# Performance work log

Hardware: AMD Instinct MI355X
Metric: run time of the kernel (lower is better)

## Reference

```python
"""Hybrid bidirectional encoder layer (parallel gated branches + product-key expert retrieval).

Inputs:
  x_prompt (BATCH, SEQ, D_MODEL), x_sample (DEC_BATCH, DEC_SEQ, D_MODEL), plus per-layer weights
  with a leading DEPTH axis (shared by both request groups).
Outputs:
  (y_prompt (BATCH, SEQ, D_MODEL), y_sample (DEC_BATCH, DEC_SEQ, D_MODEL)).

Per layer:
  h = RMSNorm(x); one combined projection h @ w_in -> [q | k | v | glu_a | glu_b | gates]
  branch A: Conformer conv module (GLU -> centred depthwise conv(31) -> LayerNorm -> swish -> pointwise to D_MODEL)
  branch B: dilated sliding-window attention, 3 head groups with (window, dilation) = (128,1),(512,4),(2048,16),
            partial rotary on the first quarter of each head dim; groups combined per head slot by softmax-denominator weights,
            then projected to D_MODEL
  merged = sigmoid(gate_B) * attn + sigmoid(gate_A) * conv; x = x + merged @ w_out
  x = x + PEER(RMSNorm(x))
Final RMSNorm.
"""
import jax, jax.numpy as jnp
from jax import lax
import numpy as np

D_MODEL = 1024
BATCH = 8
SEQ = 8192
DEPTH = 1
DEC_BATCH = 16
DEC_SEQ = 4096

HEAD_DIM = 64
N_GROUPS = 3
HEADS_PER_GROUP = 4
ATTN_WIDTH = N_GROUPS * HEADS_PER_GROUP * HEAD_DIM
ATTN_OUT_WIDTH = HEADS_PER_GROUP * HEAD_DIM
WINDOWS = (128, 512, 2048)
DILATIONS = (1, 4, 16)
ROT_DIM = HEAD_DIM // 4
ROPE_THETA = 500000.0
Q_BLOCK = 128
NEG_INF = -1e30
CONV_WIDTH = 512
CONV_KERNEL = 31
N_BRANCHES = 2
IN_COLS = 3 * ATTN_WIDTH + 2 * CONV_WIDTH + N_BRANCHES * D_MODEL
PEER_HEADS = 8
N_SUBKEYS = 128
N_EXPERTS = N_SUBKEYS * N_SUBKEYS
PEER_KEY_DIM = 256
PEER_TOPK = 16
TOKEN_BLOCK = 128
EPS = 1e-6


def rms_norm(x, g):
    xf = x.astype(jnp.float32)
    y = xf * lax.rsqrt(jnp.mean(xf * xf, axis=-1, keepdims=True) + EPS)
    return (y * g.astype(jnp.float32)).astype(x.dtype)


def partial_rotary(x, pos):
    half = ROT_DIM // 2
    inv = ROPE_THETA ** (-jnp.arange(half, dtype=jnp.float32) * 2.0 / ROT_DIM)
    ang = pos.astype(jnp.float32)[:, None] * inv[None, :]
    cos = jnp.cos(ang)[None, :, None, None, :]
    sin = jnp.sin(ang)[None, :, None, None, :]
    xf = x.astype(jnp.float32)
    x1 = xf[..., :half]
    x2 = xf[..., half:ROT_DIM]
    out = jnp.concatenate([x1 * cos - x2 * sin, x1 * sin + x2 * cos, xf[..., ROT_DIM:]], axis=-1)
    return out.astype(x.dtype)


def dilation_offsets():
    return np.stack([d * np.arange(-(w // (2 * d)), w // (2 * d) + 1)
                     for w, d in zip(WINDOWS, DILATIONS)]).astype(np.int32)


def dilated_attention(q, k, v):
    B, S = q.shape[0], q.shape[1]
    offs = jnp.asarray(dilation_offsets())
    scale = HEAD_DIM ** -0.5
    gather = jax.vmap(lambda t, ix: jnp.take(t, ix, axis=1), in_axes=(2, 0), out_axes=2)

    def block(i):
        start = i * Q_BLOCK
        pos = start + jnp.arange(Q_BLOCK, dtype=jnp.int32)
        idx = pos[None, :, None] + offs[:, None, :]
        valid = (idx >= 0) & (idx < S)
        idxc = jnp.clip(idx, 0, S - 1)
        qb = lax.dynamic_slice_in_dim(q, start, Q_BLOCK, axis=1)
        kb = gather(k, idxc)
        vb = gather(v, idxc)
        s = jnp.einsum('bqghd,bqgjhd->bqghj', qb, kb).astype(jnp.float32) * scale
        mask = jnp.transpose(valid, (1, 0, 2))[None, :, :, None, :]
        s = jnp.where(mask, s, NEG_INF)
        m = jnp.max(s, axis=-1, keepdims=True)
        p = jnp.exp(s - m)
        den = jnp.sum(p, axis=-1)
        o = jnp.einsum('bqghj,bqgjhd->bqghd', p.astype(vb.dtype), vb).astype(jnp.float32) / den[..., None]
        lse = m[..., 0] + jnp.log(den)
        w = jax.nn.softmax(lse, axis=2)
        out = jnp.sum(w[..., None] * o, axis=2)
        return out.astype(q.dtype)

    out = lax.map(block, jnp.arange(S // Q_BLOCK))
    return jnp.transpose(out, (1, 0, 2, 3, 4)).reshape(B, S, ATTN_OUT_WIDTH)


def conv_module(a, b, dw_w, dw_b, ln_g, ln_b, pw_w, pw_b):
    u = a * jax.nn.sigmoid(b)
    u = lax.conv_general_dilated(
        u, dw_w[:, None, :].astype(u.dtype), window_strides=(1,),
        padding=[(CONV_KERNEL // 2, CONV_KERNEL // 2)],
        dimension_numbers=('NWC', 'WIO', 'NWC'),
        feature_group_count=CONV_WIDTH) + dw_b
    uf = u.astype(jnp.float32)
    mu = jnp.mean(uf, axis=-1, keepdims=True)
    var = jnp.mean(jnp.square(uf - mu), axis=-1, keepdims=True)
    un = ((uf - mu) * lax.rsqrt(var + EPS) * ln_g.astype(jnp.float32) + ln_b.astype(jnp.float32)).astype(u.dtype)
    return jax.nn.silu(un) @ pw_w + pw_b


def peer(x, wq, keys, u, v):
    shape = x.shape
    t = x.reshape(-1, D_MODEL)
    n_blocks = t.shape[0] // TOKEN_BLOCK

    def block(xb):
        q = (xb @ wq).reshape(TOKEN_BLOCK, PEER_HEADS, 2, PEER_KEY_DIM // 2)
        s = jnp.einsum('thcd,hckd->thck', q, keys).astype(jnp.float32)
        s_top, i_top = lax.top_k(s, PEER_TOPK)
        cand = (s_top[:, :, 0, :, None] + s_top[:, :, 1, None, :]).reshape(TOKEN_BLOCK, PEER_HEADS, PEER_TOPK * PEER_TOPK)
        cand_id = (i_top[:, :, 0, :, None] * N_SUBKEYS + i_top[:, :, 1, None, :]).reshape(TOKEN_BLOCK, PEER_HEADS, PEER_TOPK * PEER_TOPK)
        best, sel = lax.top_k(cand, PEER_TOPK)
        ids = jnp.take_along_axis(cand_id, sel, axis=-1)
        g = jax.nn.softmax(best, axis=-1)
        u_sel = u[ids]
        v_sel = v[ids]
        act = jax.nn.gelu(jnp.einsum('td,thkd->thk', xb, u_sel).astype(jnp.float32), approximate=False)
        return jnp.einsum('thk,thkd->td', (g * act).astype(xb.dtype), v_sel)

    out = lax.map(block, t.reshape(n_blocks, TOKEN_BLOCK, D_MODEL))
    return out.reshape(shape)


def encoder_layer(x, norm1_g, w_in, b_gate, w_attn_up, conv_dw_w, conv_dw_b, conv_ln_g, conv_ln_b,
                  conv_pw_w, conv_pw_b, w_out, norm2_g, peer_wq, peer_keys, peer_u, peer_v):
    B, S, _ = x.shape
    h = rms_norm(x, norm1_g)
    proj = h @ w_in
    cuts = np.cumsum([ATTN_WIDTH, ATTN_WIDTH, ATTN_WIDTH, CONV_WIDTH, CONV_WIDTH]).tolist()
    q, k, vv, glu_a, glu_b, gates = jnp.split(proj, cuts, axis=-1)
    hs = (B, S, N_GROUPS, HEADS_PER_GROUP, HEAD_DIM)
    pos = jnp.arange(S, dtype=jnp.int32)
    q = partial_rotary(q.reshape(hs), pos)
    k = partial_rotary(k.reshape(hs), pos)
    attn = dilated_attention(q, k, vv.reshape(hs)) @ w_attn_up
    conv = conv_module(glu_a, glu_b, conv_dw_w, conv_dw_b, conv_ln_g, conv_ln_b, conv_pw_w, conv_pw_b)
    g = jax.nn.sigmoid((gates + b_gate).astype(jnp.float32)).astype(x.dtype).reshape(B, S, N_BRANCHES, D_MODEL)
    mixed = g[:, :, 0, :] * attn + g[:, :, 1, :] * conv
    x = x + mixed @ w_out
    x = x + peer(rms_norm(x, norm2_g), peer_wq, peer_keys, peer_u, peer_v)
    return x


def setup_inputs(seed: int = 0) -> dict:
    key = jax.random.key(seed)
    ks = jax.random.split(key, 20)
    f32 = jnp.float32
    nrm = lambda k, shape, s: jax.random.normal(k, shape, f32) * s
    L = DEPTH
    return {
        "x_prompt": nrm(ks[0], (BATCH, SEQ, D_MODEL), 1.0),
        "x_sample": nrm(ks[1], (DEC_BATCH, DEC_SEQ, D_MODEL), 1.0),
        "norm1_g": 1.0 + nrm(ks[2], (L, D_MODEL), 0.02),
        "w_in": nrm(ks[3], (L, D_MODEL, IN_COLS), D_MODEL ** -0.5),
        "b_gate": nrm(ks[4], (L, N_BRANCHES * D_MODEL), 0.02),
        "w_attn_up": nrm(ks[5], (L, ATTN_OUT_WIDTH, D_MODEL), ATTN_OUT_WIDTH ** -0.5),
        "conv_dw_w": nrm(ks[6], (L, CONV_KERNEL, CONV_WIDTH), CONV_KERNEL ** -0.5),
        "conv_dw_b": nrm(ks[7], (L, CONV_WIDTH), 0.02),
        "conv_ln_g": 1.0 + nrm(ks[8], (L, CONV_WIDTH), 0.02),
        "conv_ln_b": nrm(ks[9], (L, CONV_WIDTH), 0.02),
        "conv_pw_w": nrm(ks[10], (L, CONV_WIDTH, D_MODEL), CONV_WIDTH ** -0.5),
        "conv_pw_b": nrm(ks[11], (L, D_MODEL), 0.02),
        "w_out": nrm(ks[12], (L, D_MODEL, D_MODEL), D_MODEL ** -0.5),
        "norm2_g": 1.0 + nrm(ks[13], (L, D_MODEL), 0.02),
        "peer_wq": nrm(ks[14], (L, D_MODEL, PEER_HEADS * PEER_KEY_DIM), D_MODEL ** -0.5),
        "peer_keys": nrm(ks[15], (L, PEER_HEADS, 2, N_SUBKEYS, PEER_KEY_DIM // 2), (PEER_KEY_DIM // 2) ** -0.5),
        "peer_u": nrm(ks[16], (L, N_EXPERTS, D_MODEL), D_MODEL ** -0.5),
        "peer_v": nrm(ks[17], (L, N_EXPERTS, D_MODEL), (PEER_HEADS * PEER_TOPK) ** -0.5),
        "final_g": 1.0 + nrm(ks[18], (D_MODEL,), 0.02),
    }


def reference(x_prompt, x_sample, norm1_g, w_in, b_gate, w_attn_up, conv_dw_w, conv_dw_b, conv_ln_g,
              conv_ln_b, conv_pw_w, conv_pw_b, w_out, norm2_g, peer_wq, peer_keys, peer_u, peer_v, final_g):
    hp = x_prompt
    hsmp = x_sample
    for l in range(DEPTH):
        args = (norm1_g[l], w_in[l], b_gate[l], w_attn_up[l], conv_dw_w[l], conv_dw_b[l], conv_ln_g[l],
                conv_ln_b[l], conv_pw_w[l], conv_pw_b[l], w_out[l], norm2_g[l], peer_wq[l], peer_keys[l],
                peer_u[l], peer_v[l])
        hp = encoder_layer(hp, *args)
        hsmp = encoder_layer(hsmp, *args)
    y_prompt = rms_norm(hp, final_g)
    y_sample = rms_norm(hsmp, final_g)
    return (y_prompt, y_sample)
```

## Files before the change

### kernel.hip

```cpp
#include <hip/hip_runtime.h>
#include <hip/hip_cooperative_groups.h>
#include <cstdio>
#include <cmath>
#include <cstring>
namespace cg = cooperative_groups;

#define DI __device__ __forceinline__
typedef unsigned short bf16_t;
typedef short bf16x8 __attribute__((ext_vector_type(8)));
typedef short s16x4 __attribute__((ext_vector_type(4)));
typedef float f32x16 __attribute__((ext_vector_type(16)));
typedef __bf16 bf16v2 __attribute__((ext_vector_type(2)));
typedef float f32v2 __attribute__((ext_vector_type(2)));
typedef unsigned u32x4 __attribute__((ext_vector_type(4)));
typedef unsigned u32x2 __attribute__((ext_vector_type(2)));
#define SB_() __builtin_amdgcn_sched_barrier(0)
#define MFMA(a, b, c) __builtin_amdgcn_mfma_f32_32x32x16_bf16((a), (b), (c), 0, 0, 0)

constexpr int T_TOK = 131072;
constexpr int DM = 1024;
constexpr int NPANEL = T_TOK / 128;
constexpr int IN_COLS = 5376;
constexpr int N_EXP = 16384;

// ... 105 lines not shown
  const int aoff = (wm * 64 + (lane & 31)) * LDT + (lane >> 5) * 8;
  const int boff = (wn * 64 + (lane & 31)) * LDT + (lane >> 5) * 8;
  u32x4 ra0[4], rb0[4], ra1[4], rb1[4];
  gemm_ldg(ga, gb, lda, ldb, 0, ra0, rb0);
  gemm_ldg(ga, gb, lda, ldb, 64, ra1, rb1);
  __syncthreads();
  gemm_sts(sA, sB, r0, c0, ra0, rb0);
  __syncthreads();
  const int nk = K >> 6;
#pragma unroll 1
  for (int kt = 0; kt < nk; kt += 2) {
    if (kt + 2 < nk) gemm_ldg(ga, gb, lda, ldb, (kt + 2) * 64, ra0, rb0);
    gemm_mma(sA + aoff, sB + boff, acc);
    gemm_sts(sA + 128 * LDT, sB + 128 * LDT, r0, c0, ra1, rb1);
    __syncthreads();
    if (kt + 3 < nk) gemm_ldg(ga, gb, lda, ldb, (kt + 3) * 64, ra1, rb1);
    gemm_mma(sA + 128 * LDT + aoff, sB + 128 * LDT + boff, acc);
    if (kt + 2 < nk) gemm_sts(sA, sB, r0, c0, ra0, rb0);
    __syncthreads();
  }
}
DI void gemm_tile_s(const bf16_t* __restrict__ A, int lda, const bf16_t* __restrict__ B, int ldb, int K,
                    f32x16 (&acc)[2][2], char* smem) {
  const int tid = threadIdx.x, lane = tid & 63, w = tid >> 6, wm = w >> 1, wn = w & 1;
  bf16_t* sA = (bf16_t*)smem;
  bf16_t* sB = sA + 2 * 128 * LDT;
  const int r0 = tid >> 3, c0 = tid & 7;
  const bf16_t* ga = A + (size_t)r0 * lda + c0 * 8;
  const bf16_t* gb = B + (size_t)r0 * ldb + c0 * 8;
  const int aoff = (wm * 64 + (lane & 31)) * LDT + (lane >> 5) * 8;
  const int boff = (wn * 64 + (lane & 31)) * LDT + (lane >> 5) * 8;
  u32x4 ra[4], rb[4];
  gemm_ldg(ga, gb, lda, ldb, 0, ra, rb);
  __syncthreads();
  gemm_sts(sA, sB, r0, c0, ra, rb);
  __syncthreads();
  const int nk = K >> 6;
#pragma unroll 1
  for (int kt = 0; kt < nk; ++kt) {
    const int cur = kt & 1;
    if (kt + 1 < nk) gemm_ldg(ga, gb, lda, ldb, (kt + 1) * 64, ra, rb);
    gemm_mma(sA + cur * 128 * LDT + aoff, sB + cur * 128 * LDT + boff, acc);
    if (kt + 1 < nk) gemm_sts(sA + (cur ^ 1) * 128 * LDT, sB + (cur ^ 1) * 128 * LDT, r0, c0, ra, rb);
    __syncthreads();
  }
}
DI void zero_acc(f32x16 (&acc)[2][2]) {
#pragma unroll
  for (int a = 0; a < 2; ++a)
#pragma unroll
    for (int b = 0; b < 2; ++b)
#pragma unroll
      for (int i = 0; i < 16; ++i) acc[a][b][i] = 0.f;
}
DI void acc_to_lds(const f32x16 (&acc)[2][2], float* sC) {
  const int tid = threadIdx.x, lane = tid & 63, w = tid >> 6, wm = w >> 1, wn = w & 1, h = lane >> 5;
#pragma unroll
  for (int mi = 0; mi < 2; ++mi)
#pragma unroll
    for (int ni = 0; ni < 2; ++ni)
#pragma unroll
      for (int i = 0; i < 16; ++i)
        sC[(wm * 64 + mi * 32 + crow(i, h)) * LDC + wn * 64 + ni * 32 + (lane & 31)] = acc[mi][ni][i];
  __syncthreads();
}
DI void ld8(const float* s, float (&v)[8]) {
  float4 a = *(const float4*)s, b = *(const float4*)(s + 4);
  v[0] = a.x; v[1] = a.y; v[2] = a.z; v[3] = a.w; v[4] = b.x; v[5] = b.y; v[6] = b.z; v[7] = b.w;
}
DI u32x4 pack8(const float (&v)[8]) {
  u32x4 o;
  o.x = pack_bf16(v[0], v[1]); o.y = pack_bf16(v[2], v[3]); o.z = pack_bf16(v[4], v[5]); o.w = pack_bf16(v[6], v[7]);
  return o;
}

DI void transpose_tile(const float* __restrict__ src, int N, bf16_t* __restrict__ dst, int K, int k0, int n0,
                       bool is_win, float* sT) {
  const int tid = threadIdx.x;
  __syncthreads();
#pragma unroll 4
  for (int i = 0; i < 16; ++i) {
    int k = i * 4 + (tid >> 6), nn = tid & 63;
    int np = n0 + nn;
    int col = is_win ? win_colmap(np) : np;
    sT[k * 65 + nn] = src[(size_t)(k0 + k) * N + col];
  }
  __syncthreads();
#pragma unroll 4
  for (int i = 0; i < 16; ++i) {
    int nn = i * 4 + (tid >> 6), k = tid & 63;
    float v = sT[k * 65 + nn];
    dst[(size_t)(n0 + nn) * K + k0 + k] = (bf16_t)(pack_bf16(v, 0.f) & 0xffff);
  }
}
DI void convert_flat(const float* __restrict__ src, bf16_t* __restrict__ dst, size_t n4) {
  for (size_t i = (size_t)blockIdx.x * 256 + threadIdx.x; i < n4; i += (size_t)gridDim.x * 256) {
    float4 v = ((const float4*)src)[i];
    u32x2 o; o.x = pack_bf16(v.x, v.y); o.y = pack_bf16(v.z, v.w);
    ((u32x2*)dst)[i] = o;
  }
}
constexpr float U_SCALE = 64.0f, V_SCALE = 32.0f;
DI unsigned pk4_fp8(float a, float b, float c, float d) {
  int r = 0;
  r = __builtin_amdgcn_cvt_pk_fp8_f32(a, b, r, false);
  r = __builtin_amdgcn_cvt_pk_fp8_f32(c, d, r, true);
  return (unsigned)r;
}
DI void convert_fp8(const float* __restrict__ src, u32x4* __restrict__ dst, size_t n16, float sc) {
  for (size_t i = (size_t)blockIdx.x * 256 + threadIdx.x; i < n16; i += (size_t)gridDim.x * 256) {
    const float4* s4 = (const float4*)src + i * 4;
    float4 a = s4[0], b = s4[1], c = s4[2], d = s4[3];
    u32x4 o;
    o.x = pk4_fp8(a.x * sc, a.y * sc, a.z * sc, a.w * sc);
    o.y = pk4_fp8(b.x * sc, b.y * sc, b.z * sc, b.w * sc);
    o.z = pk4_fp8(c.x * sc, c.y * sc, c.z * sc, c.w * sc);
    o.w = pk4_fp8(d.x * sc, d.y * sc, d.z * sc, d.w * sc);
    const size_t e = i >> 6; const int c16 = (int)(i & 63);
    dst[(size_t)(c16 >> 4) * (N_EXP * 16) + e * 16 + (c16 & 15)] = o;
  }
}
DI void phase_prep(const Params& p, char* smem) {
  const int tid = threadIdx.x;
  float* sT = (float*)smem;
  for (int tile = blockIdx.x; tile < 2304; tile += gridDim.x) {
    int tl = tile;
    if (tl < 1344) { transpose_tile(p.w_in, IN_COLS, (bf16_t*)(p.ws + OFF_WIN), 1024, (tl / 84) * 64, (tl % 84) * 64, true, sT); continue; }
    tl -= 1344;
    if (tl < 512) { transpose_tile(p.peer_wq, 2048, (bf16_t*)(p.ws + OFF_WQ), 1024, (tl / 32) * 64, (tl % 32) * 64, false, sT); continue; }
    tl -= 512;
    if (tl < 256) { transpose_tile(p.w_out, 1024, (bf16_t*)(p.ws + OFF_WOUT), 1024, (tl / 16) * 64, (tl % 16) * 64, false, sT); continue; }
    tl -= 256;
    if (tl < 128) { transpose_tile(p.conv_pw_w, 1024, (bf16_t*)(p.ws + OFF_PW), 512, (tl / 16) * 64, (tl % 16) * 64, false, sT); continue; }
    tl -= 128;
    transpose_tile(p.w_attn_up, 1024, (bf16_t*)(p.ws + OFF_WUP), 256, (tl / 16) * 64, (tl % 16) * 64, false, sT);
  }
  convert_flat(p.peer_keys, (bf16_t*)(p.ws + OFF_KEYS), (size_t)16 * 128 * 128 / 4);
  convert_fp8(p.peer_u, (u32x4*)(p.ws + OFF_UB), (size_t)N_EXP * 1024 / 16, U_SCALE);
  convert_fp8(p.peer_v, (u32x4*)(p.ws + OFF_VB), (size_t)N_EXP * 1024 / 16, V_SCALE);
  for (int i = blockIdx.x * 256 + tid; i < T_TOK; i += gridDim.x * 256) ((float*)(p.ws + OFF_SS))[i] = 0.f;
  float* rot = (float*)(p.ws + OFF_ROT);
  for (int i = blockIdx.x * 256 + tid; i < 8192 * 8; i += gridDim.x * 256) {
    int pos = i >> 3, j = i & 7;
    float fr = j == 0 ? p.if0 : j == 1 ? p.if1 : j == 2 ? p.if2 : j == 3 ? p.if3 : j == 4 ? p.if4 : j == 5 ? p.if5 : j == 6 ? p.if6 : p.if7;
    float ang = (float)pos * fr;
    double a = (double)ang;
    double kq = rint(a * 0.15915494309189535);
    float r = (float)(a - kq * 6.283185307179586);
    rot[pos * 16 + j] = cosf(r);
    rot[pos * 16 + 8 + j] = sinf(r);
  }
  bf16_t* H = (bf16_t*)(p.ws + OFF_H);
  const int lane = tid & 63;
  for (int t = blockIdx.x * 4 + (tid >> 6); t < T_TOK; t += gridDim.x * 4) {
    const float* xr = xrow_ptr(p, t);
    float4 v[4];
    float ss = 0.f;
#pragma unroll
    for (int i = 0; i < 4; ++i) {
      v[i] = *(const float4*)(xr + i * 256 + lane * 4);
      ss += v[i].x * v[i].x + v[i].y * v[i].y + v[i].z * v[i].z + v[i].w * v[i].w;
    }
    ss = wave_sum(ss);
    float rstd = rsqrtf(ss * (1.0f / 1024.0f) + 1e-6f);
#pragma unroll
    for (int i = 0; i < 4; ++i) {
      float4 g = *(const float4*)(p.norm1_g + i * 256 + lane * 4);
      u32x2 o;
      o.x = pack_bf16(v[i].x * rstd * g.x, v[i].y * rstd * g.y);
      o.y = pack_bf16(v[i].z * rstd * g.z, v[i].w * rstd * g.w);
      *(u32x2*)(H + (size_t)t * 1024 + i * 256 + lane * 4) = o;
    }
  }
}

DI void phase_inproj(const Params& p, char* smem) {
  const int tid = threadIdx.x;
  const bf16_t* H = (const bf16_t*)(p.ws + OFF_H);
  const bf16_t* Win = (const bf16_t*)(p.ws + OFF_WIN);
  const float* rot = (const float*)(p.ws + OFF_ROT);
  bf16_t* Q = (bf16_t*)((char*)p.out + OOFF_Q);
  bf16_t* Kb = (bf16_t*)((char*)p.out + OOFF_K);
  bf16_t* U = (bf16_t*)((char*)p.out + OOFF_U);
  bf16_t* V = (bf16_t*)(p.ws + OFF_V);
  float* sC = (float*)smem;
  const int xcd = blockIdx.x & 7, slot = blockIdx.x >> 3, nslots = gridDim.x >> 3;
  for (int g = slot; g < 128 * 26; g += nslots) {
    const int pc = g / (8 * 26), rr_ = g - pc * 8 * 26;
    const int nt = rr_ >> 3, panel = xcd * 128 + pc * 8 + (rr_ & 7);
    const bf16_t* Ap = H + (size_t)panel * 128 * 1024;
    {
      f32x16 acc[2][2];
      zero_acc(acc);
      gemm_tile(Ap, 1024, Win + (size_t)nt * 128 * 1024, 1024, 1024, acc, smem);
      float* srot = (float*)(smem + 128 * LDC * 4);
      if (nt < 12) {
        const int t0p = panel * 128;
        const int pos0 = t0p < 65536 ? (t0p & 8191) : (t0p & 4095);
        const float4* rs4 = (const float4*)(rot + pos0 * 16) + tid * 2;
        float4 r0 = rs4[0], r1 = rs4[1];
        ((float4*)srot)[tid * 2] = r0; ((float4*)srot)[tid * 2 + 1] = r1;
      }
      acc_to_lds(acc, sC);
      const int c8 = tid & 15;
#pragma unroll 2
      for (int i = 0; i < 8; ++i) {
        const int row = i * 16 + (tid >> 4);
        const int t = panel * 128 + row;
        float v[8];
        ld8(sC + row * LDC + c8 * 8, v);
        if (nt < 12) {
          const int hc = c8 & 7;
          float pv[8];
#pragma unroll
          for (int j = 0; j < 8; ++j) pv[j] = __shfl_xor(v[j], 1);
          if (hc < 2) {
            const float* cs = srot + row * 16;
#pragma unroll
            for (int j = 0; j < 8; ++j) {
              float c = cs[j], s = cs[8 + j];
              v[j] = (hc == 0) ? (v[j] * c - pv[j] * s) : (pv[j] * s + v[j] * c);
            }
          }
          if (nt < 6) {
#pragma unroll
            for (int j = 0; j < 8; ++j) v[j] *= 0.125f;
            *(u32x4*)(Q + (size_t)t * 768 + nt * 128 + c8 * 8) = pack8(v);
          } else {
            *(u32x4*)(Kb + (size_t)t * 768 + (nt - 6) * 128 + c8 * 8) = pack8(v);
          }
        } else if (nt < 18) {
          *(u32x4*)(V + (size_t)t * 768 + (nt - 12) * 128 + c8 * 8) = pack8(v);
        } else {
          if (c8 < 8) {
            float b[8];
            ld8(sC + row * LDC + 64 + c8 * 8, b);
#pragma unroll
            for (int j = 0; j < 8; ++j) v[j] = v[j] * sigmoidf_(b[j]);
            *(u32x4*)(U + (size_t)t * 512 + (nt - 18) * 64 + c8 * 8) = pack8(v);
          }
        }
      }
    }
  }
}

DI void attn_item(const Params& p, int idx, char* smem) {
  const int tid = threadIdx.x, lane = tid & 63, w = tid >> 6, h = lane >> 5, l31 = lane & 31;
  const int tb = idx / 12, head = idx % 12, g = head >> 2;
  const int log2d = g * 2;
  const int t0 = tb * 128;
  const int S = t0 < 65536 ? 8192 : 4096;
  const int seq0 = t0 & ~(S - 1);
  const int li = (t0 - seq0) >> 7;
  const int r = li & ((1 << log2d) - 1), b = li >> log2d;
  const int Sc = S >> log2d;
  const bf16_t* Q = (const bf16_t*)((const char*)p.out + OOFF_Q);
  const bf16_t* Kb = (const bf16_t*)((const char*)p.out + OOFF_K);
  const bf16_t* V = (const bf16_t*)(p.ws + OFF_V);
  bf16_t* AOP = (bf16_t*)(p.ws + OFF_AOP);
  float* LSE = (float*)(p.ws + OFF_LSE);
  bf16_t* sK = (bf16_t*)smem;
  bf16_t* sV = sK + 256 * 72;
  unsigned* sV32 = (unsigned*)sV;
  const int kc0 = b * 128 - 64;
  __syncthreads();
#pragma unroll
  for (int i = 0; i < 8; ++i) {
    int chunk = tid + 256 * i;
    int key = chunk >> 3, c = chunk & 7;
    int kc = kc0 + key;
    u32x4 val = u32x4{0u, 0u, 0u, 0u};
    if (kc >= 0 && kc < Sc) val = *(const u32x4*)(Kb + (size_t)(seq0 + r + (kc << log2d)) * 768 + head * 64 + c * 8);
    *(u32x4*)(sK + key * 72 + c * 8) = val;
  }
#pragma unroll
  for (int it = 0; it < 4; ++it) {
    int pairLow = tid & 15, dc = (tid >> 4) & 7, pairHigh = (tid >> 7) + 2 * it;
    int pair = pairHigh * 16 + pairLow;
    int kcA = kc0 + 2 * pair, kcB = kcA + 1;
    u32x4 va = u32x4{0u, 0u, 0u, 0u}, vb = u32x4{0u, 0u, 0u, 0u};
    if (kcA >= 0 && kcA < Sc) va = *(const u32x4*)(V + (size_t)(seq0 + r + (kcA << log2d)) * 768 + head * 64 + dc * 8);
    if (kcB >= 0 && kcB < Sc) vb = *(const u32x4*)(V + (size_t)(seq0 + r + (kcB << log2d)) * 768 + head * 64 + dc * 8);
    unsigned wa[4] = {va.x, va.y, va.z, va.w}, wb[4] = {vb.x, vb.y, vb.z, vb.w};
#pragma unroll
    for (int j = 0; j < 4; ++j) {
      sV32[(dc * 8 + 2 * j) * 132 + pair] = (wa[j] & 0xffffu) | (wb[j] << 16);
      sV32[(dc * 8 + 2 * j + 1) * 132 + pair] = (wa[j] >> 16) | (wb[j] & 0xffff0000u);
    }
  }
  const int qi = b * 128 + 32 * w + l31;
  const int tq = seq0 + r + (qi << log2d);
  bf16x8 qf[4];
#pragma unroll
  for (int kk = 0; kk < 4; ++kk) qf[kk] = *(const bf16x8*)(Q + (size_t)tq * 768 + head * 64 + kk * 16 + h * 8);
  __syncthreads();
  f32x16 s[5];
#pragma unroll
  for (int kb = 0; kb < 5; ++kb) {
#pragma unroll
    for (int i = 0; i < 16; ++i) s[kb][i] = 0.f;
#pragma unroll
    for (int kk = 0; kk < 4; ++kk) {
      bf16x8 a = *(const bf16x8*)(sK + (32 * w + kb * 32 + l31) * 72 + kk * 16 + h * 8);
      s[kb] = MFMA(a, qf[kk], s[kb]);
    }
  }
  const int kcbase = kc0 + 32 * w;
  float mx = -1e30f;
#pragma unroll
  for (int kb = 0; kb < 5; ++kb)
#pragma unroll
    for (int i = 0; i < 16; ++i) {
      int kc = kcbase + kb * 32 + crow(i, h);
      int dd = kc - qi;
      bool valid = (kc >= 0) && (kc < Sc) && (dd >= -64) && (dd <= 64);
      float sv = valid ? s[kb][i] : -1e30f;
      s[kb][i] = sv;
      mx = fmaxf(mx, sv);
    }
  mx = fmaxf(mx, __shfl_xor(mx, 32));
  float den = 0.f;
#pragma unroll
  for (int kb = 0; kb < 5; ++kb)
#pragma unroll
    for (int i = 0; i < 16; ++i) {
      float pv = __expf(s[kb][i] - mx);
      s[kb][i] = pv;
      den += pv;
    }
  den += __shfl_xor(den, 32);
  f32x16 o[2];
#pragma unroll
  for (int i = 0; i < 16; ++i) { o[0][i] = 0.f; o[1][i] = 0.f; }
#pragma unroll
  for (int kb = 0; kb < 5; ++kb)
#pragma unroll
    for (int sidx = 0; sidx < 2; ++sidx) {
      u32x4 pk;
      pk.x = pack_bf16(s[kb][8 * sidx + 0], s[kb][8 * sidx + 1]);
      pk.y = pack_bf16(s[kb][8 * sidx + 2], s[kb][8 * sidx + 3]);
      pk.z = pack_bf16(s[kb][8 * sidx + 4], s[kb][8 * sidx + 5]);
      pk.w = pack_bf16(s[kb][8 * sidx + 6], s[kb][8 * sidx + 7]);
      bf16x8 pf = __builtin_bit_cast(bf16x8, pk);
#pragma unroll
      for (int db = 0; db < 2; ++db) {
        const bf16_t* vp = sV + (db * 32 + l31) * 264 + 32 * w + kb * 32 + 16 * sidx + 4 * h;
        s16x4 lo = *(const s16x4*)vp;
        s16x4 hi = *(const s16x4*)(vp + 8);
        bf16x8 a = __builtin_shufflevector(lo, hi, 0, 1, 2, 3, 4, 5, 6, 7);
        o[db] = MFMA(a, pf, o[db]);
      }
    }
  const float inv = 1.0f / den;
  const int hh = head & 3;
  bf16_t* dst = AOP + (size_t)tq * 768 + g * 256 + hh * 64;
#pragma unroll
  for (int db = 0; db < 2; ++db)
#pragma unroll
    for (int i4 = 0; i4 < 4; ++i4) {
      u32x2 ov;
      ov.x = pack_bf16(o[db][4 * i4 + 0] * inv, o[db][4 * i4 + 1] * inv);
      ov.y = pack_bf16(o[db][4 * i4 + 2] * inv, o[db][4 * i4 + 3] * inv);
      *(u32x2*)(dst + db * 32 + 8 * i4 + 4 * h) = ov;
    }
  if (h == 0) LSE[(size_t)tq * 12 + head] = mx + __logf(den);
}

DI void conv_item(const Params& p, int ci, char* smem) {
  const int tid = threadIdx.x;
  const int t0 = ci * 32;
  const int S = t0 < 65536 ? 8192 : 4096;
  const int seq0 = t0 & ~(S - 1);
  const bf16_t* U = (const bf16_t*)((const char*)p.out + OOFF_U);
  bf16_t* CA = (bf16_t*)(p.ws + OFF_CA);
  unsigned* sU32 = (unsigned*)smem;
  __syncthreads();
  for (int q = tid; q < 62 * 64; q += 256) {
    int row = q >> 6, c = q & 63;
    int tr = t0 - 15 + row;
    u32x4 val = u32x4{0u, 0u, 0u, 0u};
    if (tr >= seq0 && tr < seq0 + S) val = *(const u32x4*)(U + (size_t)tr * 512 + c * 8);
    *(u32x4*)(sU32 + row * 256 + c * 4) = val;
  }
  const float2 bv = *(const float2*)(p.conv_dw_b + 2 * tid);
  float* red = (float*)smem;
  float* stat = (float*)(smem + 63488);
  __syncthreads();
  float c0[32], c1[32];
#pragma unroll
  for (int t = 0; t < 32; ++t) { c0[t] = bv.x; c1[t] = bv.y; }
#pragma unroll 1
  for (int j = 0; j < 31; ++j) {
    const float2 wv = *(const float2*)(p.conv_dw_w + j * 512 + 2 * tid);
#pragma unroll
    for (int t = 0; t < 32; ++t) {
      unsigned u = sU32[(t + j) * 256 + tid];
      c0[t] += bf_lo(u) * wv.x;
      c1[t] += bf_hi(u) * wv.y;
    }
  }
  __syncthreads();
  const int tok = tid >> 3, part = tid & 7;
#pragma unroll
  for (int t = 0; t < 32; ++t) red[t * 256 + tid] = c0[t] + c1[t];
  __syncthreads();
  {
    float sacc = 0.f;
#pragma unroll 8
    for (int k = 0; k < 32; ++k) sacc += red[tok * 256 + ((k * 8 + part + tok * 8) & 255)];
    sacc += __shfl_xor(sacc, 1); sacc += __shfl_xor(sacc, 2); sacc += __shfl_xor(sacc, 4);
    if (part == 0) stat[tok] = sacc * (1.0f / 512.0f);
  }
  __syncthreads();
#pragma unroll
  for (int t = 0; t < 32; ++t) {
    float m = stat[t];
    c0[t] -= m; c1[t] -= m;
    red[t * 256 + tid] = c0[t] * c0[t] + c1[t] * c1[t];
  }
  __syncthreads();
  {
    float sacc = 0.f;
#pragma unroll 8
    for (int k = 0; k < 32; ++k) sacc += red[tok * 256 + ((k * 8 + part + tok * 8) & 255)];
    sacc += __shfl_xor(sacc, 1); sacc += __shfl_xor(sacc, 2); sacc += __shfl_xor(sacc, 4);
    if (part == 0) stat[32 + tok] = rsqrtf(sacc * (1.0f / 512.0f) + 1e-6f);
  }
  __syncthreads();
  const float2 lg = *(const float2*)(p.conv_ln_g + 2 * tid);
  const float2 lb = *(const float2*)(p.conv_ln_b + 2 * tid);
#pragma unroll
  for (int t = 0; t < 32; ++t) {
    float rs = stat[32 + t];
    float y0 = c0[t] * rs * lg.x + lb.x;
    float y1 = c1[t] * rs * lg.y + lb.y;
    y0 = y0 * sigmoidf_(y0);
    y1 = y1 * sigmoidf_(y1);
    *(unsigned*)(CA + (size_t)(t0 + t) * 512 + 2 * tid) = pack_bf16(y0, y1);
  }
}

DI void phase_mixers(const Params& p, char* smem) {
  const int n_attn = NPANEL * 12, n_conv = T_TOK / 32;
  for (int it = blockIdx.x; it < n_attn + n_conv; it += gridDim.x) {
#ifndef NO_ATTN
    if (it < n_attn) attn_item(p, it, smem);
#endif
#ifndef NO_CONV
    if (it >= n_attn) conv_item(p, it - n_attn, smem);
#endif
  }
}

DI void store_tile_bf16(const float* sC, bf16_t* dst, int ldd) {
  const int tid = threadIdx.x, c8 = tid & 15;
#pragma unroll 2
  for (int i = 0; i < 8; ++i) {
    int row = i * 16 + (tid >> 4);
    float v[8];
    ld8(sC + row * LDC + c8 * 8, v);
    *(u32x4*)(dst + (size_t)row * ldd + c8 * 8) = pack8(v);
  }
}


DI unsigned umax_(unsigned a, unsigned b) { return a > b ? a : b; }
DI unsigned umin_(unsigned a, unsigned b) { return a < b ? a : b; }
DI unsigned dpp_max16(unsigned x) {
  unsigned t;
  t = (unsigned)__builtin_amdgcn_update_dpp(0, (int)x, 0xB1, 0xF, 0xF, false); x = umax_(x, t);
  t = (unsigned)__builtin_amdgcn_update_dpp(0, (int)x, 0x4E, 0xF, 0xF, false); x = umax_(x, t);
  t = (unsigned)__builtin_amdgcn_update_dpp(0, (int)x, 0x141, 0xF, 0xF, false); x = umax_(x, t);
  t = (unsigned)__builtin_amdgcn_update_dpp(0, (int)x, 0x140, 0xF, 0xF, false); x = umax_(x, t);
  return x;
}
#define CE_(a, b) { unsigned hi_ = umax_(a, b), lo_ = umin_(a, b); a = hi_; b = lo_; }
DI unsigned top16_from8(unsigned (&v)[8], int li) {
  CE_(v[0], v[1]); CE_(v[2], v[3]); CE_(v[4], v[5]); CE_(v[6], v[7]);
  CE_(v[0], v[2]); CE_(v[1], v[3]); CE_(v[4], v[6]); CE_(v[5], v[7]);
  CE_(v[1], v[2]); CE_(v[5], v[6]);
  CE_(v[0], v[4]); CE_(v[1], v[5]); CE_(v[2], v[6]); CE_(v[3], v[7]);
  CE_(v[2], v[4]); CE_(v[3], v[5]);
  CE_(v[1], v[2]); CE_(v[3], v[4]); CE_(v[5], v[6]);
  unsigned res = 0;
#pragma unroll
  for (int it = 0; it < 16; ++it) {
    const unsigned m = dpp_max16(v[0]);
    if (li == it) res = m;
    const bool own = (v[0] == m);
#pragma unroll
    for (int q = 0; q < 7; ++q) v[q] = own ? v[q + 1] : v[q];
    v[7] = own ? 0u : v[7];
  }
  return res;
}
DI unsigned top16_from4(unsigned (&v)[4], int li) {
  CE_(v[0], v[1]); CE_(v[2], v[3]); CE_(v[0], v[2]); CE_(v[1], v[3]); CE_(v[1], v[2]);
  unsigned res = 0;
#pragma unroll
  for (int it = 0; it < 16; ++it) {
    const unsigned m = dpp_max16(v[0]);
    if (li == it) res = m;
    const bool own = (v[0] == m);
    v[0] = own ? v[1] : v[0]; v[1] = own ? v[2] : v[1]; v[2] = own ? v[3] : v[2]; v[3] = own ? 0u : v[3];
  }
  return res;
}
DI unsigned slot_ab(int s) {
  int a, b;
  if (s < 16) { a = 0; b = s; }
  else if (s < 24) { a = 1; b = s - 16; }
  else if (s < 29) { a = 2; b = s - 24; }
  else if (s < 33) { a = 3; b = s - 29; }
  else if (s < 36) { a = 4; b = s - 33; }
  else if (s < 38) { a = 5; b = s - 36; }
  else if (s < 40) { a = 6; b = s - 38; }
  else if (s < 42) { a = 7; b = s - 40; }
  else if (s < 50) { a = s - 34; b = 0; }
  else { a = 0; b = 0; }
  return (unsigned)(a | (b << 4));
}

#define PANEL_PTRS \
  bf16_t* H = (bf16_t*)(p.ws + OFF_H); \
  const bf16_t* Win = (const bf16_t*)(p.ws + OFF_WIN); \
  const bf16_t* Wup = (const bf16_t*)(p.ws + OFF_WUP); \
  const bf16_t* Pw = (const bf16_t*)(p.ws + OFF_PW); \
  const bf16_t* Wout = (const bf16_t*)(p.ws + OFF_WOUT); \
  const bf16_t* Wq = (const bf16_t*)(p.ws + OFF_WQ); \
  const bf16_t* Keys = (const bf16_t*)(p.ws + OFF_KEYS); \
  const bf16_t* CA = (const bf16_t*)(p.ws + OFF_CA); \
  bf16_t* AOP = (bf16_t*)(p.ws + OFF_AOP); \
  const float* LSE = (const float*)(p.ws + OFF_LSE); \
  bf16_t* MIX = (bf16_t*)(p.ws + OFF_V); \
  bf16_t* QP = (bf16_t*)(p.ws + OFF_QP + (size_t)blockIdx.x * 65536); \
  unsigned* topb = (unsigned*)(p.ws + OFF_QP + (size_t)blockIdx.x * 65536 + 32768); \
  float* sC = (float*)smem; \
  (void)H; (void)Win; (void)Wup; (void)Pw; (void)Wout; (void)Wq; (void)Keys; (void)CA; (void)AOP; (void)LSE; (void)MIX; (void)QP; (void)topb; (void)sC;

DI void phase_combine(const Params& p) {
  bf16_t* AOP = (bf16_t*)(p.ws + OFF_AOP);
  const float* LSE = (const float*)(p.ws + OFF_LSE);
  for (int q = blockIdx.x * 256 + threadIdx.x; q < T_TOK * 32; q += gridDim.x * 256) {
    int t = q >> 5, c = q & 31, hh = c >> 3;
    float l0 = LSE[(size_t)t * 12 + hh], l1 = LSE[(size_t)t * 12 + 4 + hh], l2 = LSE[(size_t)t * 12 + 8 + hh];
    float m = fmaxf(l0, fmaxf(l1, l2));
    float e0 = __expf(l0 - m), e1 = __expf(l1 - m), e2 = __expf(l2 - m);
    float is = 1.0f / (e0 + e1 + e2);
    e0 *= is; e1 *= is; e2 *= is;
    bf16_t* base = AOP + (size_t)t * 768 + c * 8;
    u32x4 p0 = *(const u32x4*)base, p1 = *(const u32x4*)(base + 256), p2 = *(const u32x4*)(base + 512);
    unsigned a0[4] = {p0.x, p0.y, p0.z, p0.w}, a1[4] = {p1.x, p1.y, p1.z, p1.w}, a2[4] = {p2.x, p2.y, p2.z, p2.w};
    u32x4 o;
    unsigned ov[4];
#pragma unroll
    for (int j = 0; j < 4; ++j) {
      float lo = e0 * bf_lo(a0[j]) + e1 * bf_lo(a1[j]) + e2 * bf_lo(a2[j]);
      float hi = e0 * bf_hi(a0[j]) + e1 * bf_hi(a1[j]) + e2 * bf_hi(a2[j]);
      ov[j] = pack_bf16(lo, hi);
    }
    o.x = ov[0]; o.y = ov[1]; o.z = ov[2]; o.w = ov[3];
    *(u32x4*)base = o;
  }
}

DI void phase_mixed(const Params& p, char* smem) {
  const int tid = threadIdx.x;
  PANEL_PTRS
  const int xcd = blockIdx.x & 7, slot = blockIdx.x >> 3, nslots = gridDim.x >> 3;
  for (int g = slot; g < 128 * 8; g += nslots) {
    const int pc = g >> 6, rr_ = g & 63;
    const int nt = rr_ >> 3, panel = xcd * 128 + pc * 8 + (rr_ & 7);
    const int tbase = panel * 128;
    const bf16_t* Hp = H + (size_t)tbase * 1024;
#pragma unroll 1
    for (int pass = 0; pass < 2; ++pass) {
      const int c8 = tid & 15;
      {
        f32x16 acc[2][2];
        zero_acc(acc);
        gemm_tile(Hp, 1024, Win + (size_t)(3328 + pass * 1024 + nt * 128) * 1024, 1024, 1024, acc, smem);
        acc_to_lds(acc, sC);
        const float* bgp = p.b_gate + pass * 1024 + nt * 128 + c8 * 8;
        float4 b0 = *(const float4*)bgp, b1 = *(const float4*)(bgp + 4);
#pragma unroll 4
        for (int i = 0; i < 8; ++i) {
          int row = i * 16 + (tid >> 4);
          float v[8];
          ld8(sC + row * LDC + c8 * 8, v);
          v[0] = sigmoidf_(v[0] + b0.x); v[1] = sigmoidf_(v[1] + b0.y); v[2] = sigmoidf_(v[2] + b0.z); v[3] = sigmoidf_(v[3] + b0.w);
          v[4] = sigmoidf_(v[4] + b1.x); v[5] = sigmoidf_(v[5] + b1.y); v[6] = sigmoidf_(v[6] + b1.z); v[7] = sigmoidf_(v[7] + b1.w);
          *(u32x4*)(QP + row * 128 + c8 * 8) = pack8(v);
        }
      }
      {
        f32x16 acc[2][2];
        zero_acc(acc);
        {
          const bf16_t* A2 = pass ? CA + (size_t)tbase * 512 : AOP + (size_t)tbase * 768;
          const int lda2 = pass ? 512 : 768, K2 = pass ? 512 : 256;
          const bf16_t* B2 = pass ? Pw + (size_t)(nt * 128) * 512 : Wup + (size_t)(nt * 128) * 256;
          gemm_tile_s(A2, lda2, B2, K2, K2, acc, smem);
        }
        bf16_t* dstt = MIX + (size_t)tbase * 1024 + nt * 128;
        u32x4 gqa[8], oa[8];
#pragma unroll
        for (int i = 0; i < 8; ++i) {
          int row = i * 16 + (tid >> 4);
          gqa[i] = *(const u32x4*)(QP + row * 128 + c8 * 8);
          oa[i] = u32x4{0u, 0u, 0u, 0u};
          if (pass) oa[i] = *(const u32x4*)(dstt + (size_t)row * 1024 + c8 * 8);
        }
        SB_();
        acc_to_lds(acc, sC);
        float4 b0 = make_float4(0.f, 0.f, 0.f, 0.f), b1 = b0;
        if (pass) { const float* pbp = p.conv_pw_b + nt * 128 + c8 * 8; b0 = *(const float4*)pbp; b1 = *(const float4*)(pbp + 4); }
#pragma unroll
        for (int i = 0; i < 8; ++i) {
          int row = i * 16 + (tid >> 4);
          float v[8];
          ld8(sC + row * LDC + c8 * 8, v);
          const u32x4 gq = gqa[i];
          v[0] = (v[0] + b0.x) * bf_lo(gq.x); v[1] = (v[1] + b0.y) * bf_hi(gq.x);
          v[2] = (v[2] + b0.z) * bf_lo(gq.y); v[3] = (v[3] + b0.w) * bf_hi(gq.y);
          v[4] = (v[4] + b1.x) * bf_lo(gq.z); v[5] = (v[5] + b1.y) * bf_hi(gq.z);
          v[6] = (v[6] + b1.z) * bf_lo(gq.w); v[7] = (v[7] + b1.w) * bf_hi(gq.w);
          u32x4* dp = (u32x4*)(dstt + (size_t)row * 1024 + c8 * 8);
          {
            const u32x4 o = oa[i];
            v[0] += bf_lo(o.x); v[1] += bf_hi(o.x); v[2] += bf_lo(o.y); v[3] += bf_hi(o.y);
            v[4] += bf_lo(o.z); v[5] += bf_hi(o.z); v[6] += bf_lo(o.w); v[7] += bf_hi(o.w);
          }
          *dp = pack8(v);
        }
      }
    }
  }
}

DI void phase_x1(const Params& p, char* smem) {
  const int tid = threadIdx.x;
  PANEL_PTRS
  const int xcd = blockIdx.x & 7, slot = blockIdx.x >> 3, nslots = gridDim.x >> 3;
  for (int g = slot; g < 128 * 8; g += nslots) {
    const int pc = g >> 6, rr_ = g & 63;
    const int nt = rr_ >> 3, panel = xcd * 128 + pc * 8 + (rr_ & 7);
    const int tbase = panel * 128;
    f32x16 acc[2][2];
    zero_acc(acc);
    gemm_tile(MIX + (size_t)tbase * 1024, 1024, Wout + (size_t)(nt * 128) * 1024, 1024, 1024, acc, smem);
    const int c8 = tid & 15;
    float* SSQ = (float*)(p.ws + OFF_SS);
    const float4 g2a = *(const float4*)(p.norm2_g + nt * 128 + c8 * 8), g2b = *(const float4*)(p.norm2_g + nt * 128 + c8 * 8 + 4);
    float4 xa[8], xb[8];
#pragma unroll
    for (int i = 0; i < 8; ++i) {
      const float* xr = xrow_ptr(p, tbase + i * 16 + (tid >> 4)) + nt * 128 + c8 * 8;
      xa[i] = *(const float4*)xr; xb[i] = *(const float4*)(xr + 4);
    }
    SB_();
    acc_to_lds(acc, sC);
#pragma unroll
    for (int i = 0; i < 8; ++i) {
      int row = i * 16 + (tid >> 4);
      int t = tbase + row;
      float v[8];
      ld8(sC + row * LDC + c8 * 8, v);
      float* od = p.out + (size_t)t * 1024 + nt * 128 + c8 * 8;
      v[0] += xa[i].x; v[1] += xa[i].y; v[2] += xa[i].z; v[3] += xa[i].w;
      v[4] += xb[i].x; v[5] += xb[i].y; v[6] += xb[i].z; v[7] += xb[i].w;
      *(float4*)od = make_float4(v[0], v[1], v[2], v[3]);
      *(float4*)(od + 4) = make_float4(v[4], v[5], v[6], v[7]);
      float sq = 0.f;
#pragma unroll
      for (int j = 0; j < 8; ++j) sq += v[j] * v[j];
      sq += __shfl_xor(sq, 1); sq += __shfl_xor(sq, 2); sq += __shfl_xor(sq, 4); sq += __shfl_xor(sq, 8);
      if (c8 == 0) atomicAdd(SSQ + t, sq);
      v[0] *= g2a.x; v[1] *= g2a.y; v[2] *= g2a.z; v[3] *= g2a.w; v[4] *= g2b.x; v[5] *= g2b.y; v[6] *= g2b.z; v[7] *= g2b.w;
      *(u32x4*)(H + (size_t)t * 1024 + nt * 128 + c8 * 8) = pack8(v);
    }
  }
}

DI void phase_xn2(const Params& p) {
  bf16_t* H = (bf16_t*)(p.ws + OFF_H);
  const int lane = threadIdx.x & 63;
  for (int t = blockIdx.x * 4 + (threadIdx.x >> 6); t < T_TOK; t += gridDim.x * 4) {
    const float* xr = p.out + (size_t)t * 1024;
    float4 v[4];
    float ss = 0.f;
#pragma unroll
    for (int i = 0; i < 4; ++i) {
      v[i] = *(const float4*)(xr + i * 256 + lane * 4);
      ss += v[i].x * v[i].x + v[i].y * v[i].y + v[i].z * v[i].z + v[i].w * v[i].w;
    }
    ss = wave_sum(ss);
    float rstd = rsqrtf(ss * (1.0f / 1024.0f) + 1e-6f);
#pragma unroll
    for (int i = 0; i < 4; ++i) {
      float4 g = *(const float4*)(p.norm2_g + i * 256 + lane * 4);
      u32x2 o;
      o.x = pack_bf16(v[i].x * rstd * g.x, v[i].y * rstd * g.y);
      o.y = pack_bf16(v[i].z * rstd * g.z, v[i].w * rstd * g.w);
      *(u32x2*)(H + (size_t)t * 1024 + i * 256 + lane * 4) = o;
    }
  }
}

DI void phase_peerq(const Params& p, char* smem) {
  const int tid = threadIdx.x, lane = tid & 63, w = tid >> 6;
  PANEL_PTRS
  const int li16 = lane & 15, rg = lane >> 4, gbase = lane & 48;
  const unsigned pabp = slot_ab(li16 * 4) | (slot_ab(li16 * 4 + 1) << 8) | (slot_ab(li16 * 4 + 2) << 16) | (slot_ab(li16 * 4 + 3) << 24);
  const int xcd = blockIdx.x & 7, slot = blockIdx.x >> 3, nslots = gridDim.x >> 3;
  for (int g = slot; g < 128 * 8; g += nslots) {
    const int pc = g >> 6, rr_ = g & 63;
    const int hd = rr_ >> 3, panel = xcd * 128 + pc * 8 + (rr_ & 7);
    const int tbase = panel * 128;
    const bf16_t* Hp = H + (size_t)tbase * 1024;
#pragma unroll 1
    for (int c = 0; c < 2; ++c) {
      {
        f32x16 acc[2][2];
        zero_acc(acc);
        gemm_tile(Hp, 1024, Wq + (size_t)((hd * 2 + c) * 128) * 1024, 1024, 1024, acc, smem);
        acc_to_lds(acc, sC);
        {
          const float* SSQ = (const float*)(p.ws + OFF_SS);
          const int c8 = tid & 15;
#pragma unroll 2
          for (int i = 0; i < 8; ++i) {
            int row = i * 16 + (tid >> 4);
            const float rs = rsqrtf(SSQ[tbase + row] * (1.0f / 1024.0f) + 1e-6f);
            float v[8];
            ld8(sC + row * LDC + c8 * 8, v);
#pragma unroll
            for (int j = 0; j < 8; ++j) v[j] *= rs;
            *(u32x4*)(QP + row * 128 + c8 * 8) = pack8(v);
          }
        }
        __syncthreads();
      }
      {
        f32x16 acc[2][2];
        zero_acc(acc);
        gemm_tile_s(QP, 128, Keys + (size_t)(hd * 2 + c) * 128 * 128, 128, 128, acc, smem);
        acc_to_lds(acc, sC);
      }
#ifndef TOPK_REP
#define TOPK_REP 1
#endif
#pragma unroll 1
        for (int G_ = 0; G_ < 8 * TOPK_REP; ++G_) {
          const int row = w * 32 + (G_ & 7) * 4 + rg;
          unsigned k0mine = 0;
          if (c == 1) k0mine = topb[row * 16 + li16];
          unsigned v8[8];
          {
            float f[8];
            ld8(sC + row * LDC + li16 * 8, f);
#pragma unroll
            for (int q = 0; q < 8; ++q) v8[q] = (ord_key(f[q]) & ~127u) | (unsigned)(li16 * 8 + q);
          }
          const unsigned res = top16_from8(v8, li16);
          if (c == 0) {
            topb[row * 16 + li16] = res;
          } else {
            unsigned ck[4];
#pragma unroll
            for (int q = 0; q < 4; ++q) {
              const int a = (pabp >> (8 * q)) & 15, b = (pabp >> (8 * q + 4)) & 15;
              const unsigned ka = __shfl(k0mine, gbase | a), kb_ = __shfl(res, gbase | b);
              const float sum = ord_dec(ka & ~127u) + ord_dec(kb_ & ~127u);
              const int slot = li16 * 4 + q;
              ck[q] = slot < 50 ? ((ord_key(sum) & ~63u) | (unsigned)slot) : 0u;
            }
            const unsigned best = top16_from4(ck, li16);
            const int slot_b = (int)(best & 63u);
            const unsigned pk = __shfl(pabp, gbase | (slot_b >> 2));
            const unsigned ab = (pk >> (8 * (slot_b & 3))) & 255u;
            const unsigned i0 = __shfl(k0mine, gbase | (int)(ab & 15u)) & 127u;
            const unsigned i1 = __shfl(res, gbase | (int)(ab >> 4)) & 127u;
            const int id = (int)(i0 * 128u + i1);
            const float val = ord_dec(best & ~63u);
            const float top = __shfl(val, gbase);
            const float e = __expf(val - top);
            float es = e;
            es += __shfl_xor(es, 1); es += __shfl_xor(es, 2); es += __shfl_xor(es, 4); es += __shfl_xor(es, 8);
            char* rowp = (char*)(AOP + (size_t)(tbase + row) * 768);
            ((int*)(rowp + 512))[hd * 16 + li16] = id;
            ((float*)(rowp + 1024))[hd * 16 + li16] = e / es;
          }
        }
    }
  }
}

DI float gelu_exact(float x) { return 0.5f * x * (1.0f + erff(x * 0.70710678118654752f)); }
DI float dot2bf(unsigned a, unsigned b, float c) {
  return __builtin_amdgcn_fdot2_f32_bf16(__builtin_bit_cast(bf16v2, a), __builtin_bit_cast(bf16v2, b), c, false);
}
#define FMA2(a, b, c) __builtin_elementwise_fma((a), (b), (c))
#define CVT8(w, hi) __builtin_amdgcn_cvt_pk_f32_fp8((int)(w), (hi))
DI void peer_load_u(const unsigned char* UB, const int* idl, int ch, int sub, int li, u32x4 (&buf)[4][4]) {
#pragma unroll
  for (int g = 0; g < 4; ++g) {
    const int e = idl[(ch * 4 + g) * 4 + sub];
    const u32x4* urow = (const u32x4*)(UB + (size_t)e * 1024);
#pragma unroll
    for (int i = 0; i < 4; ++i) buf[g][i] = urow[i * 16 + li];
  }
}
DI void peer_comp_u(const u32x4 (&buf)[4][4], const f32v2 (&xf)[4][8], const float* gwl, float* cbuf, int ch, int sub, int li) {
  float mine = 0.f;
#pragma unroll
  for (int g = 0; g < 4; ++g) {
    f32v2 acc2 = {0.f, 0.f};
#pragma unroll
    for (int i = 0; i < 4; ++i) {
      acc2 = FMA2(CVT8(buf[g][i].x, false), xf[i][0], acc2);
      acc2 = FMA2(CVT8(buf[g][i].x, true), xf[i][1], acc2);
      acc2 = FMA2(CVT8(buf[g][i].y, false), xf[i][2], acc2);
      acc2 = FMA2(CVT8(buf[g][i].y, true), xf[i][3], acc2);
      acc2 = FMA2(CVT8(buf[g][i].z, false), xf[i][4], acc2);
      acc2 = FMA2(CVT8(buf[g][i].z, true), xf[i][5], acc2);
      acc2 = FMA2(CVT8(buf[g][i].w, false), xf[i][6], acc2);
      acc2 = FMA2(CVT8(buf[g][i].w, true), xf[i][7], acc2);
    }
    float acc = acc2.x + acc2.y;
    acc += __shfl_xor(acc, 1); acc += __shfl_xor(acc, 2); acc += __shfl_xor(acc, 4); acc += __shfl_xor(acc, 8);
    mine = (li == g) ? acc : mine;
  }
  if (li < 4) {
    const int j = (ch * 4 + li) * 4 + sub;
    cbuf[j] = gelu_exact(mine) * gwl[j] * (1.0f / V_SCALE);
  }
}
DI void peer_load_v(const unsigned char* VB, const int* idl, int ch, int lane, u32x4 (&buf)[16]) {
#pragma unroll
  for (int r = 0; r < 16; ++r) {
    const int e = idl[ch * 16 + r];
    buf[r] = ((const u32x4*)(VB + (size_t)e * 1024))[lane];
  }
}
DI void peer_comp_v(const u32x4 (&buf)[16], const float* cbuf, int ch, f32v2 (&o2)[8]) {
#pragma unroll
  for (int r = 0; r < 16; ++r) {
    const float c = cbuf[ch * 16 + r];
    const f32v2 c2 = {c, c};
    o2[0] = FMA2(c2, CVT8(buf[r].x, false), o2[0]);
    o2[1] = FMA2(c2, CVT8(buf[r].x, true), o2[1]);
    o2[2] = FMA2(c2, CVT8(buf[r].y, false), o2[2]);
    o2[3] = FMA2(c2, CVT8(buf[r].y, true), o2[3]);
    o2[4] = FMA2(c2, CVT8(buf[r].z, false), o2[4]);
    o2[5] = FMA2(c2, CVT8(buf[r].z, true), o2[5]);
    o2[6] = FMA2(c2, CVT8(buf[r].w, false), o2[6]);
    o2[7] = FMA2(c2, CVT8(buf[r].w, true), o2[7]);
  }
}
DI void wave_lds_sync() {
  __builtin_amdgcn_fence(__ATOMIC_RELEASE, "wavefront");
  __builtin_amdgcn_wave_barrier();
  __builtin_amdgcn_fence(__ATOMIC_ACQUIRE, "wavefront");
}
DI float dpp_sum16(float x) {
  x += __builtin_bit_cast(float, __builtin_amdgcn_update_dpp(0, __builtin_bit_cast(int, x), 0xB1, 0xF, 0xF, false));
  x += __builtin_bit_cast(float, __builtin_amdgcn_update_dpp(0, __builtin_bit_cast(int, x), 0x4E, 0xF, 0xF, false));
  x += __builtin_bit_cast(float, __builtin_amdgcn_update_dpp(0, __builtin_bit_cast(int, x), 0x141, 0xF, 0xF, false));
  x += __builtin_bit_cast(float, __builtin_amdgcn_update_dpp(0, __builtin_bit_cast(int, x), 0x140, 0xF, 0xF, false));
  return x;
}
#define PEER_DOT8(B, ACC) { \
    f32v2 a2_ = {0.f, 0.f}; \
    a2_ = FMA2(CVT8((B).x, false), xf[0], a2_); a2_ = FMA2(CVT8((B).x, true), xf[1], a2_); \
    a2_ = FMA2(CVT8((B).y, false), xf[2], a2_); a2_ = FMA2(CVT8((B).y, true), xf[3], a2_); \
    a2_ = FMA2(CVT8((B).z, false), xf[4], a2_); a2_ = FMA2(CVT8((B).z, true), xf[5], a2_); \
    a2_ = FMA2(CVT8((B).w, false), xf[6], a2_); a2_ = FMA2(CVT8((B).w, true), xf[7], a2_); \
    ACC = dpp_sum16(a2_.x + a2_.y); }
#define PEER_AXPY8(B, C) { \
    const f32v2 c2_ = {(C), (C)}; \
    o2[0] = FMA2(c2_, CVT8((B).x, false), o2[0]); o2[1] = FMA2(c2_, CVT8((B).x, true), o2[1]); \
    o2[2] = FMA2(c2_, CVT8((B).y, false), o2[2]); o2[3] = FMA2(c2_, CVT8((B).y, true), o2[3]); \
    o2[4] = FMA2(c2_, CVT8((B).z, false), o2[4]); o2[5] = FMA2(c2_, CVT8((B).z, true), o2[5]); \
    o2[6] = FMA2(c2_, CVT8((B).w, false), o2[6]); o2[7] = FMA2(c2_, CVT8((B).w, true), o2[7]); }
#define PEER_LD4(BUF, TAB, IDV, Q) { _Pragma("unroll") for (int g_ = 0; g_ < 4; ++g_) \
    BUF[g_] = *(const u32x4*)((TAB) + (size_t)(IDV)[((Q) * 4 + g_) * 4 + sub] * 256 + li * 16); }
// ... 248 lines not shown
```

Baseline: 8.786 ms.

## Batch global loads for memory-level parallelism in norm, conv, combine and peer-query phases

The first RMSNorm now loads four token rows per wave before reducing, and the gain vector is hoisted out of the loop. The conv halo fill issues all sixteen global loads into registers before the LDS stores, and the depthwise weights are prefetched one group of four taps ahead. The combine loop gets an unroll hint, and the peer-query phase loads its sum-of-squares values before the accumulator spill. All of this aims to overlap global memory latency, at the cost of higher register pressure and possibly lower occupancy.

```diff
diff --git a/kernel.hip b/kernel.hip
--- a/kernel.hip
+++ b/kernel.hip
@@ -281,24 +281,30 @@
   }
   bf16_t* H = (bf16_t*)(p.ws + OFF_H);
   const int lane = tid & 63;
-  for (int t = blockIdx.x * 4 + (tid >> 6); t < T_TOK; t += gridDim.x * 4) {
-    const float* xr = xrow_ptr(p, t);
-    float4 v[4];
-    float ss = 0.f;
-#pragma unroll
-    for (int i = 0; i < 4; ++i) {
-      v[i] = *(const float4*)(xr + i * 256 + lane * 4);
-      ss += v[i].x * v[i].x + v[i].y * v[i].y + v[i].z * v[i].z + v[i].w * v[i].w;
-    }
-    ss = wave_sum(ss);
-    float rstd = rsqrtf(ss * (1.0f / 1024.0f) + 1e-6f);
-#pragma unroll
-    for (int i = 0; i < 4; ++i) {
-      float4 g = *(const float4*)(p.norm1_g + i * 256 + lane * 4);
-      u32x2 o;
-      o.x = pack_bf16(v[i].x * rstd * g.x, v[i].y * rstd * g.y);
-      o.y = pack_bf16(v[i].z * rstd * g.z, v[i].w * rstd * g.w);
-      *(u32x2*)(H + (size_t)t * 1024 + i * 256 + lane * 4) = o;
+  const float4 g1v[4] = {*(const float4*)(p.norm1_g + 0 * 256 + lane * 4), *(const float4*)(p.norm1_g + 1 * 256 + lane * 4),
+                         *(const float4*)(p.norm1_g + 2 * 256 + lane * 4), *(const float4*)(p.norm1_g + 3 * 256 + lane * 4)};
+  for (int tq = (blockIdx.x * 4 + (tid >> 6)) * 4; tq < T_TOK; tq += gridDim.x * 16) {
+    float4 v[4][4];
+#pragma unroll
+    for (int j = 0; j < 4; ++j) {
+      const float* xr = xrow_ptr(p, tq + j);
+#pragma unroll
+      for (int i = 0; i < 4; ++i) v[j][i] = *(const float4*)(xr + i * 256 + lane * 4);
+    }
+#pragma unroll
+    for (int j = 0; j < 4; ++j) {
+      float ss = 0.f;
+#pragma unroll
+      for (int i = 0; i < 4; ++i) ss += v[j][i].x * v[j][i].x + v[j][i].y * v[j][i].y + v[j][i].z * v[j][i].z + v[j][i].w * v[j][i].w;
+      ss = wave_sum(ss);
+      const float rstd = rsqrtf(ss * (1.0f / 1024.0f) + 1e-6f);
+#pragma unroll
+      for (int i = 0; i < 4; ++i) {
+        u32x2 o;
+        o.x = pack_bf16(v[j][i].x * rstd * g1v[i].x, v[j][i].y * rstd * g1v[i].y);
+        o.y = pack_bf16(v[j][i].z * rstd * g1v[i].z, v[j][i].w * rstd * g1v[i].w);
+        *(u32x2*)(H + (size_t)(tq + j) * 1024 + i * 256 + lane * 4) = o;
+      }
     }
   }
 }
@@ -505,12 +511,21 @@
   bf16_t* CA = (bf16_t*)(p.ws + OFF_CA);
   unsigned* sU32 = (unsigned*)smem;
   __syncthreads();
-  for (int q = tid; q < 62 * 64; q += 256) {
-    int row = q >> 6, c = q & 63;
-    int tr = t0 - 15 + row;
-    u32x4 val = u32x4{0u, 0u, 0u, 0u};
-    if (tr >= seq0 && tr < seq0 + S) val = *(const u32x4*)(U + (size_t)tr * 512 + c * 8);
-    *(u32x4*)(sU32 + row * 256 + c * 4) = val;
+  {
+    u32x4 uv[16];
+#pragma unroll
+    for (int i = 0; i < 16; ++i) {
+      const int q = tid + 256 * i;
+      const int row = q >> 6, c = q & 63;
+      const int tr = t0 - 15 + row;
+      uv[i] = u32x4{0u, 0u, 0u, 0u};
+      if (q < 62 * 64 && tr >= seq0 && tr < seq0 + S) uv[i] = *(const u32x4*)(U + (size_t)tr * 512 + c * 8);
+    }
+#pragma unroll
+    for (int i = 0; i < 16; ++i) {
+      const int q = tid + 256 * i;
+      if (q < 62 * 64) *(u32x4*)(sU32 + (q >> 6) * 256 + (q & 63) * 4) = uv[i];
+    }
   }
   const float2 bv = *(const float2*)(p.conv_dw_b + 2 * tid);
   float* red = (float*)smem;
@@ -519,14 +534,33 @@
   float c0[32], c1[32];
 #pragma unroll
   for (int t = 0; t < 32; ++t) { c0[t] = bv.x; c1[t] = bv.y; }
+  {
+    const float* wbase = p.conv_dw_w + 2 * tid;
+    float2 wc[4];
+#pragma unroll
+    for (int q = 0; q < 4; ++q) wc[q] = *(const float2*)(wbase + q * 512);
 #pragma unroll 1
-  for (int j = 0; j < 31; ++j) {
-    const float2 wv = *(const float2*)(p.conv_dw_w + j * 512 + 2 * tid);
-#pragma unroll
-    for (int t = 0; t < 32; ++t) {
-      unsigned u = sU32[(t + j) * 256 + tid];
-      c0[t] += bf_lo(u) * wv.x;
-      c1[t] += bf_hi(u) * wv.y;
+    for (int jo = 0; jo < 32; jo += 4) {
+      float2 wn[4];
+#pragma unroll
+      for (int q = 0; q < 4; ++q) {
+        const int jn = jo + 4 + q;
+        wn[q] = *(const float2*)(wbase + (jn < 31 ? jn : 30) * 512);
+      }
+#pragma unroll
+      for (int q = 0; q < 4; ++q) {
+        const int j = jo + q;
+        if (j < 31) {
+#pragma unroll
+          for (int t = 0; t < 32; ++t) {
+            unsigned u = sU32[(t + j) * 256 + tid];
+            c0[t] += bf_lo(u) * wc[q].x;
+            c1[t] += bf_hi(u) * wc[q].y;
+          }
+        }
+      }
+#pragma unroll
+      for (int q = 0; q < 4; ++q) wc[q] = wn[q];
     }
   }
   __syncthreads();
@@ -671,6 +705,7 @@
 DI void phase_combine(const Params& p) {
   bf16_t* AOP = (bf16_t*)(p.ws + OFF_AOP);
   const float* LSE = (const float*)(p.ws + OFF_LSE);
+#pragma unroll 4
   for (int q = blockIdx.x * 256 + threadIdx.x; q < T_TOK * 32; q += gridDim.x * 256) {
     int t = q >> 5, c = q & 31, hh = c >> 3;
     float l0 = LSE[(size_t)t * 12 + hh], l1 = LSE[(size_t)t * 12 + 4 + hh], l2 = LSE[(size_t)t * 12 + 8 + hh];
@@ -854,14 +889,20 @@
         f32x16 acc[2][2];
         zero_acc(acc);
         gemm_tile(Hp, 1024, Wq + (size_t)((hd * 2 + c) * 128) * 1024, 1024, 1024, acc, smem);
+        float ssq8[8];
+        {
+          const float* SSQ = (const float*)(p.ws + OFF_SS);
+#pragma unroll
+          for (int i = 0; i < 8; ++i) ssq8[i] = SSQ[tbase + i * 16 + (tid >> 4)];
+        }
+        SB_();
         acc_to_lds(acc, sC);
         {
-          const float* SSQ = (const float*)(p.ws + OFF_SS);
           const int c8 = tid & 15;
-#pragma unroll 2
+#pragma unroll
           for (int i = 0; i < 8; ++i) {
             int row = i * 16 + (tid >> 4);
-            const float rs = rsqrtf(SSQ[tbase + row] * (1.0f / 1024.0f) + 1e-6f);
+            const float rs = rsqrtf(ssq8[i] * (1.0f / 1024.0f) + 1e-6f);
             float v[8];
             ld8(sC + row * LDC + c8 * 8, v);
 #pragma unroll
```

After: 8.634 ms. About the same (-1.7%).
